# Kernel tuning notes

Measured on AMD Instinct MI355X. Metric: run time of the kernel, lower is better.

The kernel has to match this reference:

```python
"""Hybrid bidirectional encoder trunk (Hymba-style parallel head groups).

Each of DEPTH layers:
  h = RMSNorm(x); P = h @ W_in  (one combined projection, columns partitioned as
  [q | k | v | B | C | u])
  attention head group : 2-D neighbourhood attention over the token grid
      (row = t // GRID_W, col = t % GRID_W), window min(8, ROWS) x 16 clamped to the
      grid, QK RMS-norm, learned per-head 2-D relative position bias.
  conv channel group   : y = B * conv3_centred(C * u)  (depthwise width-3).
  per-head / per-group output RMS norm, concat, one output projection W_out, residual.
  x = x + SwiGLU(RMSNorm(x)).
Inputs : x_prompt (BATCH, SEQ, D_MODEL), x_sample (DEC_BATCH, DEC_SEQ, D_MODEL),
         per-layer weights stacked on a leading DEPTH axis.
Outputs: (y_prompt (BATCH, SEQ, D_MODEL), y_sample (DEC_BATCH, DEC_SEQ, D_MODEL)).
"""
import jax, jax.numpy as jnp
from jax import lax
import numpy as np

D_MODEL = 2048
BATCH = 2
SEQ = 16384
DEPTH = 4
DEC_BATCH = 2
DEC_SEQ = 8192

GRID_W = 64
ATTN_WIDTH = D_MODEL // 2
CONV_WIDTH = D_MODEL - ATTN_WIDTH
N_HEADS = 8
HEAD_DIM = ATTN_WIDTH // N_HEADS
CONV_GROUPS = 8
CONV_K = 3
WIN_ROWS = 8
WIN_COLS = 16
COL_BLOCK = 16
COL_BAND = 32
D_FF = -(-8 * D_MODEL // (3 * 256)) * 256
IN_WIDTH = 3 * ATTN_WIDTH + 3 * CONV_WIDTH
EPS = 1e-6
NEG_INF = -1e30


def rms_norm(x, g):
    xf = x.astype(jnp.float32)
    y = xf * lax.rsqrt(jnp.mean(xf * xf, axis=-1, keepdims=True) + EPS)
    return (y * g.astype(jnp.float32)).astype(x.dtype)


def group_rms_norm(x, g, n_groups):
    shp = x.shape
    xg = x.reshape(shp[:-1] + (n_groups, shp[-1] // n_groups)).astype(jnp.float32)
    y = xg * lax.rsqrt(jnp.mean(xg * xg, axis=-1, keepdims=True) + EPS)
    return (y.reshape(shp) * g.astype(jnp.float32)).astype(x.dtype)


def short_conv(u, w):
    pad = (CONV_K - 1) // 2
    L = u.shape[1]
    up = jnp.pad(u, ((0, 0), (pad, CONV_K - 1 - pad), (0, 0)))
    out = up[:, 0:L] * w[0]
    for j in range(1, CONV_K):
        out = out + up[:, j:j + L] * w[j]
    return out


def neighbourhood_attention(q, k, v, rpb):
    b, L, h, dh = q.shape
    rows = L // GRID_W
    kr = min(WIN_ROWS, rows)
    n_cb = GRID_W // COL_BLOCK
    qg = q.reshape(b, rows, GRID_W, h, dh)
    kg = k.reshape(b, rows, GRID_W, h, dh)
    vg = v.reshape(b, rows, GRID_W, h, dh)

    qcol = np.arange(GRID_W)
    col_start = np.clip(qcol - WIN_COLS // 2, 0, GRID_W - WIN_COLS).reshape(n_cb, COL_BLOCK)
    band_start = np.clip(np.arange(n_cb) * COL_BLOCK - (COL_BAND - COL_BLOCK) // 2,
                         0, GRID_W - COL_BAND)
    band_cols = band_start[:, None] + np.arange(COL_BAND)
    qcols_blk = qcol.reshape(n_cb, COL_BLOCK)
    kc = band_cols[:, None, :]
    cs = col_start[:, :, None]
    col_valid = (kc >= cs) & (kc < cs + WIN_COLS)
    rel_c_idx = np.clip(kc - qcols_blk[:, :, None] + WIN_COLS - 1, 0, 2 * WIN_COLS - 2)
    col_mask = jnp.where(jnp.asarray(col_valid), 0.0, NEG_INF).astype(jnp.float32)
    rpb_c = rpb.astype(jnp.float32)[:, :, rel_c_idx] + col_mask
    scale = HEAD_DIM ** -0.5

    def row_step(r):
        r0 = jnp.clip(r - WIN_ROWS // 2, 0, rows - kr)
        q_r = lax.dynamic_index_in_dim(qg, r, axis=1, keepdims=False)
        k_r = lax.dynamic_slice_in_dim(kg, r0, kr, axis=1)
        v_r = lax.dynamic_slice_in_dim(vg, r0, kr, axis=1)
        k_band = k_r[:, :, band_cols]
        v_band = v_r[:, :, band_cols]
        q_blk = q_r.reshape(b, n_cb, COL_BLOCK, h, dh)
        s = jnp.einsum('bnqhd,brnkhd->bhnqrk', q_blk, k_band,
                       preferred_element_type=jnp.float32) * scale
        rel_r = r0 + jnp.arange(kr) - r + WIN_ROWS - 1
        bias = jnp.take(rpb_c, rel_r, axis=1)
        s = s + bias.transpose(0, 2, 3, 1, 4)[None]
        p = jax.nn.softmax(s.reshape(b, h, n_cb, COL_BLOCK, kr * COL_BAND), axis=-1)
        p = p.reshape(s.shape).astype(v.dtype)
        o = jnp.einsum('bhnqrk,brnkhd->bnqhd', p, v_band)
        return o.reshape(b, GRID_W, h, dh)

    out = lax.map(row_step, jnp.arange(rows))
    return out.transpose(1, 0, 2, 3, 4).reshape(b, L, h, dh)


def encoder_layer(x, norm1, w_in, q_gain, k_gain, rpb, conv_w, attn_out_gain,
                  conv_out_gain, w_out, norm2, w_gate, w_up, w_down):
    b, L, _ = x.shape
    hn = rms_norm(x, norm1)
    proj = hn @ w_in
    a = ATTN_WIDTH
    c = CONV_WIDTH
    q = proj[..., 0:a].reshape(b, L, N_HEADS, HEAD_DIM)
    k = proj[..., a:2 * a].reshape(b, L, N_HEADS, HEAD_DIM)
    v = proj[..., 2 * a:3 * a].reshape(b, L, N_HEADS, HEAD_DIM)
    gate_b = proj[..., 3 * a:3 * a + c]
    gate_c = proj[..., 3 * a + c:3 * a + 2 * c]
    u = proj[..., 3 * a + 2 * c:3 * a + 3 * c]
    q = rms_norm(q, q_gain)
    k = rms_norm(k, k_gain)
    attn = neighbourhood_attention(q, k, v, rpb).reshape(b, L, a)
    attn = group_rms_norm(attn, attn_out_gain, N_HEADS)
    conv = gate_b * short_conv(gate_c * u, conv_w)
    conv = group_rms_norm(conv, conv_out_gain, CONV_GROUPS)
    x = x + jnp.concatenate([attn, conv], axis=-1) @ w_out
    hn2 = rms_norm(x, norm2)
    x = x + (jax.nn.silu(hn2 @ w_gate) * (hn2 @ w_up)) @ w_down
    return x


def setup_inputs(seed: int = 0) -> dict:
    key = jax.random.key(seed)
    ks = jax.random.split(key, 16)
    f32 = jnp.float32
    nrm = lambda k, shape, s: jax.random.normal(k, shape, f32) * s
    return {
        "x_prompt": nrm(ks[0], (BATCH, SEQ, D_MODEL), 1.0),
        "x_sample": nrm(ks[1], (DEC_BATCH, DEC_SEQ, D_MODEL), 1.0),
        "norm1": 1.0 + nrm(ks[2], (DEPTH, D_MODEL), 0.05),
        "w_in": nrm(ks[3], (DEPTH, D_MODEL, IN_WIDTH), D_MODEL ** -0.5),
        "q_gain": 1.0 + nrm(ks[4], (DEPTH, HEAD_DIM), 0.05),
        "k_gain": 1.0 + nrm(ks[5], (DEPTH, HEAD_DIM), 0.05),
        "rpb": nrm(ks[6], (DEPTH, N_HEADS, 2 * WIN_ROWS - 1, 2 * WIN_COLS - 1), 0.5),
        "conv_w": nrm(ks[7], (DEPTH, CONV_K, CONV_WIDTH), CONV_K ** -0.5),
        "attn_out_gain": 1.0 + nrm(ks[8], (DEPTH, ATTN_WIDTH), 0.05),
        "conv_out_gain": 1.0 + nrm(ks[9], (DEPTH, CONV_WIDTH), 0.05),
        "w_out": nrm(ks[10], (DEPTH, D_MODEL, D_MODEL), D_MODEL ** -0.5),
        "norm2": 1.0 + nrm(ks[11], (DEPTH, D_MODEL), 0.05),
        "w_gate": nrm(ks[12], (DEPTH, D_MODEL, D_FF), D_MODEL ** -0.5),
        "w_up": nrm(ks[13], (DEPTH, D_MODEL, D_FF), D_MODEL ** -0.5),
        "w_down": nrm(ks[14], (DEPTH, D_FF, D_MODEL), D_FF ** -0.5),
    }


def reference(x_prompt, x_sample, norm1, w_in, q_gain, k_gain, rpb, conv_w,
              attn_out_gain, conv_out_gain, w_out, norm2, w_gate, w_up, w_down):
    y_prompt = x_prompt
    y_sample = x_sample
    for i in range(DEPTH):
        y_prompt = encoder_layer(y_prompt, norm1[i], w_in[i], q_gain[i], k_gain[i], rpb[i],
                                 conv_w[i], attn_out_gain[i], conv_out_gain[i], w_out[i],
                                 norm2[i], w_gate[i], w_up[i], w_down[i])
        y_sample = encoder_layer(y_sample, norm1[i], w_in[i], q_gain[i], k_gain[i], rpb[i],
                                 conv_w[i], attn_out_gain[i], conv_out_gain[i], w_out[i],
                                 norm2[i], w_gate[i], w_up[i], w_down[i])
    return (y_prompt, y_sample)
```

## Files before the change

### kernel.hip

```cpp
#include <hip/hip_runtime.h>
#include <cstdio>
#include <cstdint>

__device__ __forceinline__ int tid_of(int wv) { asm volatile("" : "+s"(wv)); unsigned z = 0u; asm volatile("" : "+v"(z));
    return (wv << 6) | (int)__builtin_amdgcn_mbcnt_hi(~0u, __builtin_amdgcn_mbcnt_lo(~0u, z)); }
namespace pg8 {
#define PG8_LAS __attribute__((address_space(3)))
typedef unsigned short bf16_t;
typedef short bf16x8 __attribute__((ext_vector_type(8)));
typedef float f32x4 __attribute__((ext_vector_type(4)));
typedef unsigned u32x4 __attribute__((ext_vector_type(4)));
constexpr int BM = 256, BK = 64, HALF = 128, HTB = HALF * BK * 2  , STAGE_BYTES = 8 * HTB, NXCD = 8, WGM = 4;

__host__ __device__ __forceinline__ int lds_byte(int r, int c) { const int st = (r >> 4) * 2 + (c >> 5), rr = r & 15, cc = c & 31, ob = rr * 64 + cc * 2; return st * 1024 + (ob ^ (((ob >> 9) & 1) << 5)); }
__host__ __device__ __forceinline__ void stage_rc(int b, int& R, int& C) { const int st = b / 1024, sb = b % 1024, swz = sb ^ (((sb >> 9) & 1) << 5); R = (st >> 1) * 16 + swz / 64; C = (st & 1) * 32 + (swz % 64) / 2; }
__host__ __device__ __forceinline__ int perm32(int rho) { const int n = rho >> 4, i = rho & 15; return 8 * (i >> 2) + 4 * n + (i & 3); }

struct Unit { int pm, pn; };
struct Gemm { const bf16_t* A; const bf16_t* Bt; int M, N, K; };

struct StaticOrder {
    int nM, nN, nwg, G, c;
    __host__ __device__ void init(int M, int N, int G_, int c_) { nM = M / BM; nN = N / BM; nwg = nM * nN; G = G_; c = c_; }
    __host__ __device__ bool next(int i, Unit& u) const {
        const long L = (long)i * G + c; if (L >= nwg) return false;
        int wgid = (int)L; { const int q = nwg / NXCD, r = nwg % NXCD, xcd = wgid % NXCD, off = wgid / NXCD; wgid = (xcd < r ? xcd * (q + 1) : r * (q + 1) + (xcd - r) * q) + off; }
        const int nig = WGM * nN, gid = wgid / nig, fm = gid * WGM, gsz = (nM - fm) < WGM ? (nM - fm) : WGM;
        u.pm = fm + ((wgid % nig) % gsz); u.pn = (wgid % nig) / gsz; return true;
    }
    __device__ __forceinline__ void a_ready(const Unit&) const {}
    __device__ __forceinline__ void done(const Unit&) const {}
    __device__ __forceinline__ void tail(int, int, int) const {}
};

struct StealOrder {
    StaticOrder so; int S0, ntail; unsigned* ctr; PG8_LAS volatile int* slot;
    __device__ void init(int M, int N, int G_, int c_, int S0_, unsigned* ctr_, PG8_LAS volatile int* slot_) { so.init(M, N, G_, c_); S0 = S0_; ctr = ctr_; slot = slot_; ntail = so.nwg - S0_ * G_; }
    __device__ __forceinline__ bool unit_of(int wgid, Unit& u) const {
        const int nig = WGM * so.nN, gid = wgid / nig, fm = gid * WGM, gsz = (so.nM - fm) < WGM ? (so.nM - fm) : WGM;
        u.pm = fm + ((wgid % nig) % gsz); u.pn = (wgid % nig) / gsz; return true; }
    __device__ __forceinline__ bool next(int i, Unit& u) const {
        if (i < S0) return so.next(i, u);
        const int w = __builtin_amdgcn_readfirstlane(slot[i & 1]); if (w < 0) return false;
        return unit_of(w, u);
    }
    __device__ __forceinline__ void a_ready(const Unit&) const {}
    __device__ __forceinline__ void done(const Unit&) const {}
    __device__ __forceinline__ void tail(int i, int wid, int lane) const {
        if (i + 2 < S0 || wid != 0) return;
        if (lane == 0) {
            const unsigned t = __hip_atomic_fetch_add(ctr, 1u, __ATOMIC_RELAXED, __HIP_MEMORY_SCOPE_AGENT);
            int w = -1;
            if ((int)t < ntail) { const int q = so.nwg / NXCD, per = ntail / NXCD, xcd = (int)t % NXCD, v = (int)t / NXCD; w = xcd * q + (q - per) + v; }
            slot[i & 1] = w;
        }
        asm volatile("s_waitcnt lgkmcnt(0)" ::: "memory");
    }
};

__device__ __forceinline__ unsigned cvt_pk_bf16(float lo, float hi) { unsigned r; asm volatile("v_cvt_pk_bf16_f32 %0, %1, %2" : "=v"(r) : "v"(lo), "v"(hi)); return r; }

constexpr float RMS_EPS = 1e-6f;
__device__ __forceinline__ float rsvq(float x) { return rsqrtf(x); }

__device__ __forceinline__ void load_rows8(const float* p, int row0, float (&v)[2][4]) {
#pragma unroll
    for (int ai = 0; ai < 2; ++ai)
#pragma unroll
        for (int m = 0; m < 4; ++m) v[ai][m] = p[row0 + ai * HALF + m * 16];
    asm volatile("" : "+v"(v[0][0]), "+v"(v[0][1]), "+v"(v[0][2]), "+v"(v[0][3]), "+v"(v[1][0]), "+v"(v[1][1]), "+v"(v[1][2]), "+v"(v[1][3]));
}

typedef int i32x4 __attribute__((ext_vector_type(4)));
__device__ __forceinline__ f32x4 tof4(const f32x4& a) { return a; }
__device__ __forceinline__ f32x4 tof4(const i32x4& a) { return (f32x4){(float)a[0], (float)a[1], (float)a[2], (float)a[3]}; }
struct EpiInProj {
    static constexpr bool PERM = true, AFTER_DRAIN = false;
    bf16_t* P; const float* rs1; const float* qg; const float* kg; PG8_LAS float* tab; const float* sbc;
    template <class AccT>
    __device__ __forceinline__ void operator()(const AccT (&acc)[2][2][4][2], const Unit& u, int wr, int wc, int fr, int fq) const {
        const int row0 = u.pm * BM + wr * 64 + fr, col0 = u.pn * BM + wc * 32 + 8 * fq;
        const bool isq = u.pn < 4, isqk = u.pn < 8;
        f32x4 cs[2][2];
#pragma unroll
        for (int bj = 0; bj < 2; ++bj)
#pragma unroll
            for (int n = 0; n < 2; ++n) cs[bj][n] = sbc ? *(const f32x4*)(sbc + col0 + bj * HALF + 4 * n) : (f32x4){1.f, 1.f, 1.f, 1.f};
        if (isqk) {
            float cf[8];
            { const int d0 = wc * 32 + 8 * fq; const float* gp = isq ? qg : kg; const float sc = isq ? 0.08838834764831845f * 1.4426950408889634f : 1.0f;
#pragma unroll
              for (int j = 0; j < 8; ++j) cf[j] = gp[d0 + j] * sc; }
            float rsv[2][4]; load_rows8(rs1, row0, rsv);
#pragma unroll
            for (int ai = 0; ai < 2; ++ai)
#pragma unroll
                for (int m = 0; m < 4; ++m) {
                    const int rl = ai * HALF + wr * 64 + m * 16 + fr;
                    const float rs = rsv[ai][m];
#pragma unroll
                    for (int bj = 0; bj < 2; ++bj) {
                        const f32x4 v0 = tof4(acc[ai][bj][m][0]) * (cs[bj][0] * rs), v1 = tof4(acc[ai][bj][m][1]) * (cs[bj][1] * rs);
                        float s = (v0[0] * v0[0] + v0[1] * v0[1]) + (v0[2] * v0[2] + v0[3] * v0[3]) + (v1[0] * v1[0] + v1[1] * v1[1]) + (v1[2] * v1[2] + v1[3] * v1[3]);
                        s += __shfl_xor(s, 16); s += __shfl_xor(s, 32);
                        if (fq == 0) tab[rl * 8 + bj * 4 + wc] = s;
                    }
                }
            asm volatile("s_waitcnt lgkmcnt(0)" ::: "memory"); __builtin_amdgcn_s_barrier(); asm volatile("" ::: "memory");
#pragma unroll
            for (int ai = 0; ai < 2; ++ai)
#pragma unroll
                for (int m = 0; m < 4; ++m) {
                    const int rl = ai * HALF + wr * 64 + m * 16 + fr;
                    bf16_t* rowp = P + (size_t)(u.pm * BM + rl) * 5120 + col0;
#pragma unroll
                    for (int bj = 0; bj < 2; ++bj) {
                        const f32x4 t = *(const PG8_LAS f32x4*)(tab + rl * 8 + bj * 4);
                        const float rn = rsvq(((t[0] + t[1]) + (t[2] + t[3])) * (1.0f / 128.0f) + RMS_EPS) * rsv[ai][m];
                        const f32x4 v0 = tof4(acc[ai][bj][m][0]) * (cs[bj][0] * rn), v1 = tof4(acc[ai][bj][m][1]) * (cs[bj][1] * rn);
                        u32x4 w; w.x = cvt_pk_bf16(v0[0] * cf[0], v0[1] * cf[1]); w.y = cvt_pk_bf16(v0[2] * cf[2], v0[3] * cf[3]);
                        w.z = cvt_pk_bf16(v1[0] * cf[4], v1[1] * cf[5]); w.w = cvt_pk_bf16(v1[2] * cf[6], v1[3] * cf[7]);
                        *(u32x4*)(rowp + bj * HALF) = w;
                    }
                }
        } else if (u.pn >= 16) {
            float rsv[2][4]; load_rows8(rs1, row0, rsv);
            const f32x4 cp0 = cs[0][0] * cs[1][0], cp1 = cs[0][1] * cs[1][1];
            bf16_t* cup = P + 4096 + (u.pn - 16) * HALF + wc * 32 + 8 * fq;
#pragma unroll
            for (int ai = 0; ai < 2; ++ai)
#pragma unroll
                for (int m = 0; m < 4; ++m) {
                    const int r = row0 + ai * HALF + m * 16;
                    const float rs2 = rsv[ai][m] * rsv[ai][m];
                    const f32x4 v0 = tof4(acc[ai][0][m][0]) * tof4(acc[ai][1][m][0]) * (cp0 * rs2), v1 = tof4(acc[ai][0][m][1]) * tof4(acc[ai][1][m][1]) * (cp1 * rs2);
                    u32x4 w; w.x = cvt_pk_bf16(v0[0], v0[1]); w.y = cvt_pk_bf16(v0[2], v0[3]); w.z = cvt_pk_bf16(v1[0], v1[1]); w.w = cvt_pk_bf16(v1[2], v1[3]);
                    *(u32x4*)(cup + (size_t)r * 5120) = w;
// ... 480 lines not shown
#pragma unroll
      for (int i = 0; i < 32; ++i) { const int kk = 2 * i + (lane >> 5); tv[i] = W[(size_t)(k0 + kk) * N + n0 + (lane & 31)]; }
#pragma unroll
      for (int i = 0; i < 32; ++i) { const int kk = 2 * i + (lane >> 5); float v = tv[i]; if (gain) v *= gain[k0 + kk]; scr[kk * 33 + (lane & 31)] = v; } }
    LDS_WAIT(); asm volatile("" ::: "memory");
    const int n = lane >> 1, half = lane & 1;
    const float cm = __builtin_bit_cast(float, cmax[out_row0 + n]), inv = cm > 0.f ? 127.0f / cm : 0.f;
    const LAS float* s = scr + (32 * half) * 33 + n;
    float vv[32];
#pragma unroll
    for (int j = 0; j < 32; ++j) vv[j] = s[j * 33];
    if (ROT) { wht_regs<32>(vv);
#pragma unroll
        for (int j = 0; j < 32; ++j) vv[j] *= (1.0f / 32.0f); }
    unsigned w[8];
#pragma unroll
    for (int j = 0; j < 8; ++j) w[j] = q8x4(vv[4 * j], vv[4 * j + 1], vv[4 * j + 2], vv[4 * j + 3], inv);
    GAS v4u* dst = (GAS v4u*)(W8 + (size_t)(out_row0 + n) * K + k0 + 32 * half);
    dst[0] = (v4u){w[0], w[1], w[2], w[3]}; dst[1] = (v4u){w[4], w[5], w[6], w[7]};
    LDS_WAIT(); asm volatile("" ::: "memory");
}

__device__ __forceinline__ void pa_colmax(Frame& F, const float* w_gate, const float* w_up, const float* norm2, unsigned* cmax, const float* w_down, unsigned* cmaxd, const float* w_out, const float* aog, const float* cog, unsigned* cmaxo, const float* w_in, const float* norm1, unsigned* cmaxi) {
    const int gw = F.vcu * NWAVES + F.wave, NGW = F.G * NWAVES;
    constexpr int NB = FF / 64, PER_MAT = (D / 64) * NB, NITEMS = DEPTH * 2 * PER_MAT;
    for (int it = gw; it < NITEMS; it += NGW) {
        const int layer = it / (2 * PER_MAT), r0 = it - layer * 2 * PER_MAT, isup = r0 / PER_MAT, r = r0 - isup * PER_MAT, kb = r / NB, nb = r - kb * NB;
        const float* Wp = (isup ? w_up : w_gate) + (size_t)layer * D * FF + (size_t)(64 * kb) * FF + 64 * nb + F.lane;
        const float* gp = norm2 + layer * D + 64 * kb;
        float mx = 0.f;
#pragma unroll 32
        for (int k = 0; k < 64; ++k) mx = fmaxf(mx, fabsf(Wp[(size_t)k * FF] * gp[k]));
        const int n = 64 * nb + F.lane, row = n + (n / 128) * 128 + isup * 128;
        atomicMax(cmax + layer * NGU + row, __builtin_bit_cast(unsigned, mx));
    }
    constexpr int NBD = D / 64, PER_D = (FF / 64) * NBD, NITEMS_D = DEPTH * PER_D;
    for (int it = gw; it < NITEMS_D; it += NGW) {
        const int layer = it / PER_D, r = it - layer * PER_D, kb = r / NBD, nb = r - kb * NBD;
        const float* Wp = w_down + (size_t)layer * FF * D + (size_t)(64 * kb) * D + 64 * nb + F.lane;
        float mx = 0.f;
#pragma unroll
        for (int hb = 0; hb < 2; ++hb) { float vv[32];
#pragma unroll
            for (int k = 0; k < 32; ++k) vv[k] = Wp[(size_t)(32 * hb + k) * D];
            wht_regs<32>(vv);
#pragma unroll
            for (int k = 0; k < 32; ++k) mx = fmaxf(mx, fabsf(vv[k] * (1.0f / 32.0f))); }
        atomicMax(cmaxd + layer * D + 64 * nb + F.lane, __builtin_bit_cast(unsigned, mx));
    }
    constexpr int PER_O = (D / 64) * NBD, NITEMS_O = DEPTH * PER_O;
    for (int it = gw; it < NITEMS_O; it += NGW) {
        const int layer = it / PER_O, r = it - layer * PER_O, kb = r / NBD, nb = r - kb * NBD;
        const float* Wp = w_out + (size_t)layer * D * D + (size_t)(64 * kb) * D + 64 * nb + F.lane;
        const float* gp = (64 * kb < AW) ? aog + layer * AW + 64 * kb : cog + layer * AW + 64 * kb - AW;
        float mx = 0.f;
#pragma unroll
        for (int hb = 0; hb < 2; ++hb) { float vv[32];
#pragma unroll
            for (int k = 0; k < 32; ++k) vv[k] = Wp[(size_t)(32 * hb + k) * D] * gp[32 * hb + k];
            wht_regs<32>(vv);
#pragma unroll
            for (int k = 0; k < 32; ++k) mx = fmaxf(mx, fabsf(vv[k] * (1.0f / 32.0f))); }
        atomicMax(cmaxo + layer * D + 64 * nb + F.lane, __builtin_bit_cast(unsigned, mx));
    }
    constexpr int NBI = NIN / 64, PER_I = (D / 64) * NBI;
    for (int it = gw; it < (DEPTH - P1I8_FROM) * PER_I; it += NGW) {
        const int layer = P1I8_FROM + it / PER_I, r = it % PER_I, kb = r / NBI, nb = r - kb * NBI;
        const float* Wp = w_in + (size_t)layer * D * NIN + (size_t)(64 * kb) * NIN + 64 * nb + F.lane;
        const float* gp = norm1 + layer * D + 64 * kb;
        float mx = 0.f;
#pragma unroll 32
        for (int k = 0; k < 64; ++k) mx = fmaxf(mx, fabsf(Wp[(size_t)k * NIN] * gp[k]));
        atomicMax(cmaxi + layer * NIN + in_dst_col(64 * nb + F.lane), __builtin_bit_cast(unsigned, mx));
    }
}

struct LayerW { const float *norm1, *w_in, *qg, *kg, *rpb, *conv_w, *aog, *cog, *w_out, *norm2, *w_gate, *w_up, *w_down; };

__device__ __forceinline__ void p0_weights(Frame& F, const LayerW& W, bf16* Win_t, signed char* Wout8, signed char* Wgu8, signed char* Wd8, const unsigned* cmax, float* sb, const unsigned* cmaxd, const unsigned* cmaxo, const bool yi8, const unsigned* cmaxi, const bool xi8, const int part) {
    LAS float* scr = (LAS float*)(F.lds + RING_OFF + F.wave * 16384);
    const int gw = F.vcu * NWAVES + F.wave, NGW = F.G * NWAVES;
    constexpr int I_IN = (D / 64) * (NIN / 32), I_OUT = (D / 64) * (D / 32), I_G = (D / 64) * (FF / 32), I_D = (FF / 64) * (D / 32);
    constexpr int NITEMS = I_IN + I_OUT + 2 * I_G + I_D, NA = I_IN + I_OUT + 2 * I_G;
    const int it_lo = (part == 3) ? NA : 0, it_hi = (part == 1) ? NA : (part == 2 ? 0 : NITEMS);
    for (int it = it_lo + gw; it < it_hi; it += NGW) {
        int r = it;
        if (r < I_IN) { const int nblk = NIN / 32, kb = r / nblk, nb = r % nblk; if (xi8) p0_q8_item<false>(W.w_in, D, NIN, (signed char*)Win_t, 64 * kb, 32 * nb, in_dst_col(32 * nb), W.norm1, cmaxi, scr, F.lane); else p0_transpose_item(W.w_in, D, NIN, Win_t, 64 * kb, 32 * nb, in_dst_col(32 * nb), W.norm1, scr, F.lane); continue; } r -= I_IN;
        if (r < I_OUT) { const int nblk = D / 32, kb = r / nblk, nb = r % nblk; if (yi8) p0_q8_item<true>(W.w_out, D, D, Wout8, 64 * kb, 32 * nb, 32 * nb, (64 * kb < AW) ? W.aog : W.cog - AW, cmaxo, scr, F.lane); else p0_transpose_item(W.w_out, D, D, (bf16*)Wout8, 64 * kb, 32 * nb, 32 * nb, nullptr, scr, F.lane); continue; } r -= I_OUT;
        if (r < I_G) { const int nblk = FF / 32, kb = r / nblk, nb = r % nblk, n0 = 32 * nb; p0_q8_item<false>(W.w_gate, D, FF, Wgu8, 64 * kb, n0, n0 + (n0 / 128) * 128, W.norm2, cmax, scr, F.lane); continue; } r -= I_G;
        if (r < I_G) { const int nblk = FF / 32, kb = r / nblk, nb = r % nblk, n0 = 32 * nb; p0_q8_item<false>(W.w_up, D, FF, Wgu8, 64 * kb, n0, n0 + (n0 / 128) * 128 + 128, W.norm2, cmax, scr, F.lane); continue; } r -= I_G;
        { const int nblk = D / 32, kb = r / nblk, nb = r % nblk; p0_q8_item<true>(W.w_down, FF, D, Wd8, 64 * kb, 32 * nb, 32 * nb, nullptr, cmaxd, scr, F.lane); }
    }
    if (part == 1 || part == 3) return;
    if (xi8) for (int i = F.vcu * 512 + F.tid; i < NIN; i += F.G * 512) sb[NGU + 2 * D + i] = __builtin_bit_cast(float, cmaxi[i]) * (1.0f / 127.0f);
    for (int i = F.vcu * 512 + F.tid; i < NGU + 2 * D; i += F.G * 512) sb[i] = __builtin_bit_cast(float, i < NGU ? cmax[i] : (i < NGU + D ? cmaxd[i - NGU] : cmaxo[i - NGU - D])) * (1.0f / 127.0f);
}

__device__ __forceinline__ void p0_x(Frame& F, const float* xp, const float* xs, float* out, bf16* XB, float* ss0) {
    const int gw = F.vcu * NWAVES + F.wave, NGW = F.G * NWAVES;
    for (int m0 = gw; m0 < M; m0 += 2 * NGW) {
        f32x4 v[2][8];
#pragma unroll
        for (int rr = 0; rr < 2; ++rr) { const int m = m0 + rr * NGW;
            const float* src = (m < M_P) ? xp + (size_t)m * D : xs + (size_t)(m - M_P) * D;
            const GAS f32x4* xr = (const GAS f32x4*)src + F.lane;
#pragma unroll
            for (int j = 0; j < 8; ++j) v[rr][j] = xr[64 * j]; }
#pragma unroll
        for (int rr = 0; rr < 2; ++rr) { const int m = m0 + rr * NGW;
            GAS v2u* brow = (GAS v2u*)(XB + (size_t)m * D) + F.lane;
            float s = 0.f;
#pragma unroll
            for (int j = 0; j < 8; ++j) { const f32x4 w = v[rr][j]; s += (w.x * w.x + w.y * w.y) + (w.z * w.z + w.w * w.w);
                v2u b; b.x = pk2(w.x, w.y); b.y = pk2(w.z, w.w); brow[64 * j] = b; }
            s = wave_sum(s);
            if (F.lane == 0) ss0[m] = rsqrtf(s * (1.0f / 2048.0f) + 1e-6f); }
    }
}

__device__ __forceinline__ void reduce_rs(Frame& F, const float* SSP, float* rs) {
    for (int r = F.vcu * 512 + F.tid; r < M; r += F.G * 512) {
        float s = 0.f;
#pragma unroll 8
        for (int j = 0; j < 32; ++j) s += SSP[(size_t)j * M + r];
        rs[r] = rsqrtf(s * (1.0f / 2048.0f) + 1e-6f);
    }
}

__device__ __forceinline__ void r_quant(Frame& F, const float* SSP, const bf16* XB, signed char* XQ, float* rs2, float* rowf) {
    const int gw = F.vcu * NWAVES + F.wave, NGW = F.G * NWAVES, lane = F.lane;
    constexpr int RB = 4;
    for (int m0 = gw; m0 < M; m0 += RB * NGW) {
        v4u v[RB][4];
#pragma unroll
        for (int rr = 0; rr < RB; ++rr) { const int m = m0 + rr * NGW; const bool ok = m < M; const int mc = ok ? m : gw;
            const GAS v4u* xr = (const GAS v4u*)(XB + (size_t)mc * D) + lane;
#pragma unroll
            for (int j = 0; j < 4; ++j) v[rr][j] = xr[64 * j]; }
#pragma unroll
        for (int rr = 0; rr < RB; ++rr) { const int m = m0 + rr * NGW; if (m >= M) break;
            float f[4][8]; float mx = 0.f, sq = 0.f;
#pragma unroll
            for (int j = 0; j < 4; ++j) { f[j][0] = bflo(v[rr][j].x); f[j][1] = bfhi(v[rr][j].x); f[j][2] = bflo(v[rr][j].y); f[j][3] = bfhi(v[rr][j].y); f[j][4] = bflo(v[rr][j].z); f[j][5] = bfhi(v[rr][j].z); f[j][6] = bflo(v[rr][j].w); f[j][7] = bfhi(v[rr][j].w);
#pragma unroll
                for (int e = 0; e < 8; ++e) { mx = fmaxf(mx, fabsf(f[j][e])); sq += f[j][e] * f[j][e]; } }
            mx = wave_max(mx);
            const float rstd = rsqrtf(wave_sum(sq) * (1.0f / 2048.0f) + 1e-6f);
            const float inv = mx > 0.f ? 127.0f / mx : 0.f;
            GAS v2u* qr = (GAS v2u*)(XQ + (size_t)m * D) + lane;
#pragma unroll
            for (int j = 0; j < 4; ++j) qr[64 * j] = (v2u){q8x4(f[j][0], f[j][1], f[j][2], f[j][3], inv), q8x4(f[j][4], f[j][5], f[j][6], f[j][7], inv)};
            if (lane == 0) { rs2[m] = rstd; rowf[m] = mx * (1.0f / 127.0f) * rstd; }
        }
    }
}

__device__ __forceinline__ void h_quant_row(const v4u (&v)[11], const int m, const int lane, const float s1, const float s2, signed char* H8, float* hs) {
    float f[11][8]; float mx = 0.f;
#pragma unroll
    for (int j = 0; j < 11; ++j) {
        f[j][0] = bflo(v[j].x); f[j][1] = bfhi(v[j].x); f[j][2] = bflo(v[j].y); f[j][3] = bfhi(v[j].y); f[j][4] = bflo(v[j].z); f[j][5] = bfhi(v[j].z); f[j][6] = bflo(v[j].w); f[j][7] = bfhi(v[j].w);
        wht_regs<8>(f[j]);
#pragma unroll
        for (int e = 0; e < 8; ++e) { const float p = dpp_xor1(f[j][e]); f[j][e] = fmaf(f[j][e], s1, p); }
#pragma unroll
        for (int e = 0; e < 8; ++e) { const float p = dpp_xor2(f[j][e]); f[j][e] = fmaf(f[j][e], s2, p); mx = fmaxf(mx, fabsf(f[j][e])); }
    }
    mx = wave_max(mx);
    const float inv = mx > 0.f ? 127.0f / mx : 0.f;
    GAS v2u* qr = (GAS v2u*)(H8 + (size_t)m * FF) + lane;
#pragma unroll
    for (int j = 0; j < 11; ++j) qr[64 * j] = (v2u){q8x4(f[j][0], f[j][1], f[j][2], f[j][3], inv), q8x4(f[j][4], f[j][5], f[j][6], f[j][7], inv)};
    if (lane == 0) hs[m] = mx * (1.0f / 127.0f);
}
__device__ __forceinline__ void h_quant(Frame& F, const bf16* H, signed char* H8, float* hs) {
    const int gw = F.vcu * NWAVES + F.wave, NGW = F.G * NWAVES, lane = F.lane;
// ... 238 lines not shown
#pragma unroll
        for (int i = 0; i < 4; ++i) {
            const float bv[8] = {bflo(bb[i].x), bfhi(bb[i].x), bflo(bb[i].y), bfhi(bb[i].y), bflo(bb[i].z), bfhi(bb[i].z), bflo(bb[i].w), bfhi(bb[i].w)};
            float y[8]; float s = 0.f;
#pragma unroll
            for (int e = 0; e < 8; ++e) { y[e] = bv[e] * (w[0][e] * cu[i][e] + w[1][e] * cu[i + 1][e] + w[2][e] * cu[i + 2][e]); s += y[e] * y[e]; }
            s += __shfl_xor(s, 1); s += __shfl_xor(s, 2); s += __shfl_xor(s, 4); s += __shfl_xor(s, 8);
            const float rn = rsqrtf(s * (1.0f / 128.0f) + 1e-6f);
            if (!yi8) { v4u o; o.x = pk2(y[0] * rn * gn[0], y[1] * rn * gn[1]); o.y = pk2(y[2] * rn * gn[2], y[3] * rn * gn[3]); o.z = pk2(y[4] * rn * gn[4], y[5] * rn * gn[5]); o.w = pk2(y[6] * rn * gn[6], y[7] * rn * gn[7]);
                *(GAS v4u*)((bf16*)Y + (size_t)(t0 + i) * D + AW + ch) = o; continue; }
#pragma unroll
            for (int e = 0; e < 8; ++e) y[e] *= rn;
            wht_regs<8>(y);
#pragma unroll
            for (int e = 0; e < 8; ++e) { float v = y[e]; float p = dpp_xor1(v); v = fmaf(v, s1, p); p = dpp_xor2(v); y[e] = fmaf(v, s2, p); }
            *(GAS v2u*)(Y + (size_t)(t0 + i) * D + AW + ch) = (v2u){q8x4c(y[0], y[1], y[2], y[3], YQ), q8x4c(y[4], y[5], y[6], y[7], YQ)};
        }
    };
    constexpr int NI = M / 2;
    v4u ca[6], ba[4], cb[6], bq[4];
    if (gw < NI) CV_LOAD(ca, ba, gw);
    for (int it = gw; it < NI; it += 2 * NGW) {
        const int i1 = it + NGW, i2 = i1 + NGW;
        if (i1 < NI) CV_LOAD(cb, bq, i1);
        compute(ca, ba, it);
        if (i1 >= NI) break;
        if (i2 < NI) CV_LOAD(ca, ba, i2);
        compute(cb, bq, i1);
    }
#undef CV_LOAD
}

struct Args { const float* in[15]; float* out; unsigned char* ws; int ph_lo, ph_hi, li, pad; };
constexpr int PH_PER_LAYER = 8, N_PHASES = 1 + DEPTH * PH_PER_LAYER;
typedef __attribute__((address_space(4))) const unsigned long long kau64;
__device__ __forceinline__ kau64* karg() { kau64* p = (kau64*)__builtin_amdgcn_kernarg_segment_ptr(); asm volatile("" : "+s"(p)); return p; }
#define KA_IN(ka, i) ((const float*)(const GAS float*)(ka)[i])
#define KA_OUT(ka) ((float*)(GAS float*)(ka)[15])
#define KA_WS(ka) ((unsigned char*)(GAS unsigned char*)(ka)[16])
#define KA_LO(ka) ((int)(unsigned)((ka)[17] & 0xffffffffull))
#define KA_HI(ka) ((int)(unsigned)((ka)[17] >> 32))

__device__ __forceinline__ int opaque_bx() { int bx = blockIdx.x; asm volatile("" : "+s"(bx)); return bx; }
__device__ __forceinline__ Frame make_frame(LAS unsigned char* lds, const int wv) {
    Frame F; F.lds = lds; F.MISC = (volatile LAS unsigned*)(lds + MISC_OFF);
    { int t_ = tid_of(wv); asm volatile("" : "+v"(t_)); F.tid = t_; } F.lane = F.tid & 63; F.wave = __builtin_amdgcn_readfirstlane(F.tid >> 6);
    F.G = gridDim.x; { int bx = blockIdx.x; asm volatile("" : "+s"(bx)); F.vcu = (F.G % 8 == 0) ? (bx % 8) * (F.G / 8) + bx / 8 : bx; }
    F.ctl = nullptr; return F;
}
__device__ __forceinline__ LayerW make_lw(kau64* ka, int layer) {
    LayerW W;
    W.norm1 = KA_IN(ka, 2) + (size_t)layer * D; W.w_in = KA_IN(ka, 3) + (size_t)layer * D * NIN; W.qg = KA_IN(ka, 4) + layer * HD; W.kg = KA_IN(ka, 5) + layer * HD;
    W.rpb = KA_IN(ka, 6) + (size_t)layer * NH * 15 * 31; W.conv_w = KA_IN(ka, 7) + (size_t)layer * 3 * AW; W.aog = KA_IN(ka, 8) + layer * AW; W.cog = KA_IN(ka, 9) + layer * AW;
    W.w_out = KA_IN(ka, 10) + (size_t)layer * D * D; W.norm2 = KA_IN(ka, 11) + (size_t)layer * D;
    W.w_gate = KA_IN(ka, 12) + (size_t)layer * D * FF; W.w_up = KA_IN(ka, 13) + (size_t)layer * D * FF; W.w_down = KA_IN(ka, 14) + (size_t)layer * FF * D;
    return W;
}
__device__ __forceinline__ void seam(LAS unsigned char* lds, int k, const int wv) {
    kau64* ka = karg();
    if (!(KA_LO(ka) <= k + 1 && k + 1 < KA_HI(ka))) return;
    XcdBarrier b; b.bar = (unsigned*)(KA_WS(ka) + WS_CTL) + CW_BAR; b.x = xb_xcc_id(); b.st = (volatile LAS unsigned*)(lds + MISC_OFF) + 8;
    xcd_barrier(b, wv);
}
__device__ __forceinline__ bool in_range(int k) { kau64* ka = karg(); return KA_LO(ka) <= k && k < KA_HI(ka); }

__global__ void __launch_bounds__(NWAVES * 64, 2) enc_fwd(Args args) {
    extern __shared__ __attribute__((aligned(16))) unsigned char lds_raw[];
    LAS unsigned char* lds = (LAS unsigned char*)lds_raw;
    const int wv = __builtin_amdgcn_readfirstlane((int)threadIdx.x >> 6);
    for (int u = tid_of(wv); u < (LDS_BYTES - LDSCTL_OFF) / 4; u += NWAVES * 64) ((LAS unsigned*)(lds + LDSCTL_OFF))[u] = 0u;
    __syncthreads();
    { kau64* ka = karg(); (void)xcd_barrier_post((unsigned*)(KA_WS(ka) + WS_CTL) + CW_BAR, (volatile LAS unsigned*)(lds + MISC_OFF) + 8, wv); }

    if (in_range(0)) {
        kau64* ka = karg(); unsigned char* ws = KA_WS(ka); Frame F = make_frame(lds, wv);
        for (int rep = 0; rep < DUPN(32); ++rep) pa_colmax(F, KA_IN(ka, 12), KA_IN(ka, 13), KA_IN(ka, 11), (unsigned*)(ws + WS_CMAX), KA_IN(ka, 14), (unsigned*)(ws + WS_CMAXD), KA_IN(ka, 10), KA_IN(ka, 8), KA_IN(ka, 9), (unsigned*)(ws + WS_CMAXO), KA_IN(ka, 3), KA_IN(ka, 2), (unsigned*)(ws + WS_CMAXI));
        __syncthreads();
        seam(lds, 0, wv);
    }
    for (int layer = 0; layer < DEPTH; ++layer) {
        const int pb = 1 + layer * PH_PER_LAYER;
        if (in_range(pb + 0)) {
            kau64* ka = karg(); unsigned char* ws = KA_WS(ka); Frame F = make_frame(lds, wv); const LayerW W = make_lw(ka, layer);
            if (layer == 0) p0_weights(F, W, (bf16*)(ws + WS_WIN), (signed char*)(ws + WS_WOUT), (signed char*)(ws + WS_WGU), (signed char*)(ws + WS_WD), (const unsigned*)(ws + WS_CMAX) + layer * NGU, (float*)(ws + WS_SB), (const unsigned*)(ws + WS_CMAXD) + layer * D, (const unsigned*)(ws + WS_CMAXO) + layer * D, layer >= P3I8_FROM, (const unsigned*)(ws + WS_CMAXI) + layer * NIN, layer >= P1I8_FROM, 1);
            p0_weights(F, W, (bf16*)(ws + WS_WIN), (signed char*)(ws + WS_WOUT), (signed char*)(ws + WS_WGU), (signed char*)(ws + WS_WD), (const unsigned*)(ws + WS_CMAX) + layer * NGU, (float*)(ws + WS_SB), (const unsigned*)(ws + WS_CMAXD) + layer * D, (const unsigned*)(ws + WS_CMAXO) + layer * D, layer >= P3I8_FROM, (const unsigned*)(ws + WS_CMAXI) + layer * NIN, layer >= P1I8_FROM, 2);
            if (layer == 0) p0_x(F, KA_IN(ka, 0), KA_IN(ka, 1), KA_OUT(ka), (bf16*)(ws + WS_XB), (float*)(ws + WS_RS));
            else if (layer >= P1I8_FROM) r_quant(F, (const float*)(ws + WS_SSP), (const bf16*)(ws + WS_XB), (signed char*)(ws + WS_XQ), (float*)(ws + WS_RS), (float*)(ws + WS_RS) + 4 * M);
            else reduce_rs(F, (const float*)(ws + WS_SSP), (float*)(ws + WS_RS));
            __syncthreads();
            seam(lds, pb + 0, wv);
        }
        if (in_range(pb + 1)) {
            kau64* ka = karg(); unsigned char* ws = KA_WS(ka);
            if (layer >= P1I8_FROM && P1I8_FROM > 0) {
            pg8::Gemm g{(const bf16*)(ws + WS_XQ), (const bf16*)(ws + WS_WIN), M, NIN, D / 2}; pg8::StaticOrder S; S.init(M, NIN, (int)gridDim.x, opaque_bx());
            pg8::EpiInProj E{(bf16*)(ws + WS_P), (const float*)(ws + WS_RS) + 4 * M, KA_IN(ka, 4) + layer * HD, KA_IN(ka, 5) + layer * HD, (LAS float*)(lds + QKTAB_OFF), (const float*)(ws + WS_SB) + NGU + 2 * D};
            pg8::gemm_phase<pg8::EpiInProj, pg8::StaticOrder, PG8_ALIGN, PG8_SP2, true>(lds + RING_OFF, g, S, E, wv);
            } else {
            pg8::Gemm g{(const bf16*)(ws + WS_XB), (const bf16*)(ws + WS_WIN), M, NIN, D}; pg8::StaticOrder S; S.init(M, NIN, (int)gridDim.x, opaque_bx());
            pg8::EpiInProj E{(bf16*)(ws + WS_P), (const float*)(ws + WS_RS), KA_IN(ka, 4) + layer * HD, KA_IN(ka, 5) + layer * HD, (LAS float*)(lds + QKTAB_OFF), nullptr};
            for (int rep = 0; rep < DUPN(8); ++rep) pg8::gemm_phase<pg8::EpiInProj, pg8::StaticOrder, PG8_ALIGN, PG8_SP2>(lds + RING_OFF, g, S, E, wv);
            }
            { Frame F = make_frame(lds, wv); const LayerW W = make_lw(ka, layer);
              p0_weights(F, W, (bf16*)(ws + WS_WIN), (signed char*)(ws + WS_WOUT), (signed char*)(ws + WS_WGU), (signed char*)(ws + WS_WD), (const unsigned*)(ws + WS_CMAX) + layer * NGU, (float*)(ws + WS_SB), (const unsigned*)(ws + WS_CMAXD) + layer * D, (const unsigned*)(ws + WS_CMAXO) + layer * D, layer >= P3I8_FROM, (const unsigned*)(ws + WS_CMAXI) + layer * NIN, layer >= P1I8_FROM, 3);
              __syncthreads(); }
            seam(lds, pb + 1, wv);
        }
        if (in_range(pb + 2)) {
            kau64* ka = karg(); unsigned char* ws = KA_WS(ka); Frame F = make_frame(lds, wv);
            for (int rep = 0; rep < DUPN(64); ++rep) att::attention(lds, (const bf16*)(ws + WS_P), (signed char*)(ws + WS_Y), KA_IN(ka, 6) + (size_t)layer * NH * 15 * 31, KA_IN(ka, 8) + layer * AW, KA_IN(ka, 4) + layer * HD, KA_IN(ka, 5) + layer * HD, layer >= P3I8_FROM, F.vcu, wv);
            for (int rep = 0; rep < DUPN(128); ++rep) p2_conv(F, (const bf16*)(ws + WS_P), (signed char*)(ws + WS_Y), KA_IN(ka, 7) + (size_t)layer * 3 * AW, KA_IN(ka, 9) + layer * AW, layer >= P3I8_FROM);
            for (int rep = 0; rep < DUPN(2) - 1; ++rep) {
            att::attention(lds, (const bf16*)(ws + WS_P), (signed char*)(ws + WS_Y), KA_IN(ka, 6) + (size_t)layer * NH * 15 * 31, KA_IN(ka, 8) + layer * AW, KA_IN(ka, 4) + layer * HD, KA_IN(ka, 5) + layer * HD, layer >= P3I8_FROM, F.vcu, wv);
            p2_conv(F, (const bf16*)(ws + WS_P), (signed char*)(ws + WS_Y), KA_IN(ka, 7) + (size_t)layer * 3 * AW, KA_IN(ka, 9) + layer * AW, layer >= P3I8_FROM);
            __syncthreads(); }
            __syncthreads();
            seam(lds, pb + 2, wv);
        }
        if (in_range(pb + 3)) {
            kau64* ka = karg(); unsigned char* ws = KA_WS(ka);
            if (layer >= P3I8_FROM) {
            pg8::Gemm g{(const bf16*)(ws + WS_Y), (const bf16*)(ws + WS_WOUT), M, D, D / 2}; pg8::StaticOrder S; S.init(M, D, (int)gridDim.x, opaque_bx());
            pg8::EpiResidI8 E{nullptr, (bf16*)(ws + WS_XB), nullptr, nullptr, (const float*)(ws + WS_SB) + NGU + D, YS};
            pg8::gemm_phase<pg8::EpiResidI8, pg8::StaticOrder, PG8_ALIGN, PG8_SP2, true>(lds + RING_OFF, g, S, E, wv);
            } else {
            pg8::Gemm g{(const bf16*)(ws + WS_Y), (const bf16*)(ws + WS_WOUT), M, D, D}; pg8::StaticOrder S; S.init(M, D, (int)gridDim.x, opaque_bx());
            pg8::EpiResid E{nullptr, (bf16*)(ws + WS_XB), nullptr};
            pg8::gemm_phase<pg8::EpiResid, pg8::StaticOrder, PG8_ALIGN, PG8_SP2>(lds + RING_OFF, g, S, E, wv);
            }
            seam(lds, pb + 3, wv);
        }
        if (in_range(pb + 4)) {
            kau64* ka = karg(); unsigned char* ws = KA_WS(ka); Frame F = make_frame(lds, wv);
            for (int rep = 0; rep < DUPN(4); ++rep) r_quant(F, (const float*)(ws + WS_SSP), (const bf16*)(ws + WS_XB), (signed char*)(ws + WS_XQ), (float*)(ws + WS_RS) + M, (float*)(ws + WS_RS) + 2 * M);
            __syncthreads();
            seam(lds, pb + 4, wv);
        }
        if (in_range(pb + 5)) {
            kau64* ka = karg(); unsigned char* ws = KA_WS(ka);
            pg8::Gemm g{(const bf16*)(ws + WS_XQ), (const bf16*)(ws + WS_WGU), M, NGU, D / 2};
            pg8::StealOrder S; S.init(M, NGU, (int)gridDim.x, opaque_bx(), P4_STATIC_STEPS, (unsigned*)(ws + WS_CTL) + CW_STEAL + 64 * layer, (volatile LAS int*)(lds + LDSCTL_OFF + 512));
            pg8::EpiGateUpI8 E{(bf16*)(ws + WS_H), (const float*)(ws + WS_RS) + 2 * M, (const float*)(ws + WS_SB)};
            pg8::gemm_phase<pg8::EpiGateUpI8, pg8::StealOrder, PG8_ALIGN, PG8_SP2, true>(lds + RING_OFF, g, S, E, wv);
            seam(lds, pb + 5, wv);
        }
        if (in_range(pb + 6)) {
            kau64* ka = karg(); unsigned char* ws = KA_WS(ka); Frame F = make_frame(lds, wv);
            h_quant(F, (const bf16*)(ws + WS_H), (signed char*)(ws + WS_H8), (float*)(ws + WS_RS) + 3 * M);
            __syncthreads();
            seam(lds, pb + 6, wv);
        }
        if (in_range(pb + 7)) {
            kau64* ka = karg(); unsigned char* ws = KA_WS(ka); const bool lastl = (layer == DEPTH - 1);
            pg8::Gemm g{(const bf16*)(ws + WS_H8), (const bf16*)(ws + WS_WD), M, D, FF / 2}; pg8::StaticOrder S; S.init(M, D, (int)gridDim.x, opaque_bx());
            pg8::EpiResidI8 E{lastl ? KA_OUT(ka) : nullptr, (bf16*)(ws + WS_XB), (layer + 1 < P1I8_FROM) ? (float*)(ws + WS_SSP) : nullptr, (const float*)(ws + WS_RS) + 3 * M, (const float*)(ws + WS_SB) + NGU, 0.f};
            pg8::gemm_phase<pg8::EpiResidI8, pg8::StaticOrder, PG8_ALIGN, PG8_SP2, true>(lds + RING_OFF, g, S, E, wv);
            if (!lastl) { Frame F = make_frame(lds, wv); const LayerW Wn = make_lw(ka, layer + 1);
                p0_weights(F, Wn, (bf16*)(ws + WS_WIN), (signed char*)(ws + WS_WOUT), (signed char*)(ws + WS_WGU), (signed char*)(ws + WS_WD), (const unsigned*)(ws + WS_CMAX) + (layer + 1) * NGU, (float*)(ws + WS_SB), (const unsigned*)(ws + WS_CMAXD) + (layer + 1) * D, (const unsigned*)(ws + WS_CMAXO) + (layer + 1) * D, layer + 1 >= P3I8_FROM, (const unsigned*)(ws + WS_CMAXI) + (layer + 1) * NIN, layer + 1 >= P1I8_FROM, 1);
                __syncthreads();
                seam(lds, pb + 7, wv); }
        }
    }
    { kau64* ka = karg();
      if (KA_HI(ka) == N_PHASES && xb_ld((unsigned*)(KA_WS(ka) + WS_CTL) + CW_BAR + XB_TMO) != 0u) {
          float* X = KA_OUT(ka); const float q = __builtin_nanf("");
          for (size_t i = (size_t)blockIdx.x * 512 + tid_of(wv); i < (size_t)M * D / 64; i += (size_t)gridDim.x * 512) X[i * 64] = q; } }
}

extern "C" void kernel_launch(void* const* d_in, const int* in_sizes, int n_in, void* d_out, int out_size, void* d_ws, size_t ws_size, hipStream_t stream) {
    static int grid = 0;
    if (grid == 0) {
        if (n_in != 15 || out_size != M * D || ws_size < WS_END) { fprintf(stderr, "kernel_launch: unexpected shapes (n_in %d, out %d, ws %zu)\n", n_in, out_size, ws_size); grid = -1; return; }
        int dev = 0, cus = 0, per_cu = 0;
        if (hipGetDevice(&dev) != hipSuccess || hipDeviceGetAttribute(&cus, hipDeviceAttributeMultiprocessorCount, dev) != hipSuccess) { grid = -1; return; }
        if (hipFuncSetAttribute((const void*)enc_fwd, hipFuncAttributeMaxDynamicSharedMemorySize, LDS_BYTES) != hipSuccess) { fprintf(stderr, "kernel_launch: hipFuncSetAttribute failed\n"); grid = -1; return; }
        if (hipOccupancyMaxActiveBlocksPerMultiprocessor(&per_cu, (const void*)enc_fwd, NWAVES * 64, LDS_BYTES) != hipSuccess || per_cu < 1) { fprintf(stderr, "kernel_launch: occupancy query says %d\n", per_cu); }
        (void)hipGetLastError();
        grid = cus;
    }
    if (grid < 0) return;
    if (hipMemsetAsync((char*)d_ws, 0, ZERO_BYTES, stream) != hipSuccess) { fprintf(stderr, "kernel_launch: memset failed\n"); return; }
    Args a{};
    for (int i = 0; i < 15; ++i) a.in[i] = (const float*)d_in[i];
    a.out = (float*)d_out; a.ws = (unsigned char*)d_ws;
    constexpr int NL = MK_N_LAUNCHES;
    for (int li = 0; li < NL; ++li) {
        a.ph_lo = (NL == 1) ? 0 : li; a.ph_hi = (NL == 1) ? N_PHASES : li + 1; a.li = (NL == 1) ? 0 : 0; a.pad = 0;
        hipLaunchKernelGGL(enc_fwd, dim3(grid), dim3(NWAVES * 64), LDS_BYTES, stream, a);
        const hipError_t le = hipPeekAtLastError();
        if (le != hipSuccess) { fprintf(stderr, "kernel_launch: launch failed: %s\n", hipGetErrorName(le)); break; }
    }
}
```

Measured before the change: 12.14 ms.

## Use per-XCD work-steal counters with front/back claiming and consolidate weight prep

Replaces the single global atomic tail counter in the gate/up GEMM work-stealing order with per-XCD 64-bit counters. Each workgroup claims tiles from the front of its own XCD's tail range and, once that range is exhausted, steals from the back of other XCDs' ranges, tracking exhausted XCDs in an LDS mask. This aims to cut atomic contention and keep tiles on the XCD that owns their cache. Separately, the deferred part-3 weight preparation that ran after the in-projection GEMM is moved into the layer-start phase, so all of that layer's weight prep runs before the GEMM instead of being split around it.

```diff
diff --git a/kernel.hip b/kernel.hip
--- a/kernel.hip
+++ b/kernel.hip
@@ -34,8 +34,8 @@
 };
 
 struct StealOrder {
-    StaticOrder so; int S0, ntail; unsigned* ctr; PG8_LAS volatile int* slot;
-    __device__ void init(int M, int N, int G_, int c_, int S0_, unsigned* ctr_, PG8_LAS volatile int* slot_) { so.init(M, N, G_, c_); S0 = S0_; ctr = ctr_; slot = slot_; ntail = so.nwg - S0_ * G_; }
+    StaticOrder so; int S0, per; unsigned long long* ctr; PG8_LAS volatile int* slot;
+    __device__ void init(int M, int N, int G_, int c_, int S0_, unsigned long long* ctr_, PG8_LAS volatile int* slot_) { so.init(M, N, G_, c_); S0 = S0_; ctr = ctr_; slot = slot_; per = (so.nwg - S0_ * G_) / NXCD; }
     __device__ __forceinline__ bool unit_of(int wgid, Unit& u) const {
         const int nig = WGM * so.nN, gid = wgid / nig, fm = gid * WGM, gsz = (so.nM - fm) < WGM ? (so.nM - fm) : WGM;
         u.pm = fm + ((wgid % nig) % gsz); u.pn = (wgid % nig) / gsz; return true; }
@@ -49,10 +49,18 @@
     __device__ __forceinline__ void tail(int i, int wid, int lane) const {
         if (i + 2 < S0 || wid != 0) return;
         if (lane == 0) {
-            const unsigned t = __hip_atomic_fetch_add(ctr, 1u, __ATOMIC_RELAXED, __HIP_MEMORY_SCOPE_AGENT);
+            const int q = so.nwg / NXCD, x = so.c % NXCD;
+            unsigned mask = (i + 2 == S0) ? 0u : (unsigned)slot[2];
             int w = -1;
-            if ((int)t < ntail) { const int q = so.nwg / NXCD, per = ntail / NXCD, xcd = (int)t % NXCD, v = (int)t / NXCD; w = xcd * q + (q - per) + v; }
-            slot[i & 1] = w;
+            for (int j = 0; j < NXCD && w < 0; ++j) {
+                const int y = (x + j) % NXCD;
+                if ((mask >> y) & 1u) continue;
+                const unsigned long long old = __hip_atomic_fetch_add(ctr + 32 * y, j == 0 ? 1ull : (1ull << 32), __ATOMIC_RELAXED, __HIP_MEMORY_SCOPE_AGENT);
+                const int f = (int)(unsigned)(old & 0xffffffffull), b = (int)(unsigned)(old >> 32);
+                if (f + b < per) w = y * q + (q - per) + (j == 0 ? f : per - 1 - b);
+                else mask |= 1u << y;
+            }
+            slot[2] = (int)mask; slot[i & 1] = w;
         }
         asm volatile("s_waitcnt lgkmcnt(0)" ::: "memory");
     }
@@ -699,7 +707,7 @@
     const int gw = F.vcu * NWAVES + F.wave, NGW = F.G * NWAVES;
     constexpr int I_IN = (D / 64) * (NIN / 32), I_OUT = (D / 64) * (D / 32), I_G = (D / 64) * (FF / 32), I_D = (FF / 64) * (D / 32);
     constexpr int NITEMS = I_IN + I_OUT + 2 * I_G + I_D, NA = I_IN + I_OUT + 2 * I_G;
-    const int it_lo = (part == 3) ? NA : 0, it_hi = (part == 1) ? NA : (part == 2 ? 0 : NITEMS);
+    const int it_lo = (part == 2) ? NA : 0, it_hi = (part == 1) ? NA : NITEMS;
     for (int it = it_lo + gw; it < it_hi; it += NGW) {
         int r = it;
         if (r < I_IN) { const int nblk = NIN / 32, kb = r / nblk, nb = r % nblk; if (xi8) p0_q8_item<false>(W.w_in, D, NIN, (signed char*)Win_t, 64 * kb, 32 * nb, in_dst_col(32 * nb), W.norm1, cmaxi, scr, F.lane); else p0_transpose_item(W.w_in, D, NIN, Win_t, 64 * kb, 32 * nb, in_dst_col(32 * nb), W.norm1, scr, F.lane); continue; } r -= I_IN;
@@ -708,7 +716,7 @@
         if (r < I_G) { const int nblk = FF / 32, kb = r / nblk, nb = r % nblk, n0 = 32 * nb; p0_q8_item<false>(W.w_up, D, FF, Wgu8, 64 * kb, n0, n0 + (n0 / 128) * 128 + 128, W.norm2, cmax, scr, F.lane); continue; } r -= I_G;
         { const int nblk = D / 32, kb = r / nblk, nb = r % nblk; p0_q8_item<true>(W.w_down, FF, D, Wd8, 64 * kb, 32 * nb, 32 * nb, nullptr, cmaxd, scr, F.lane); }
     }
-    if (part == 1 || part == 3) return;
+    if (part == 1) return;
     if (xi8) for (int i = F.vcu * 512 + F.tid; i < NIN; i += F.G * 512) sb[NGU + 2 * D + i] = __builtin_bit_cast(float, cmaxi[i]) * (1.0f / 127.0f);
     for (int i = F.vcu * 512 + F.tid; i < NGU + 2 * D; i += F.G * 512) sb[i] = __builtin_bit_cast(float, i < NGU ? cmax[i] : (i < NGU + D ? cmaxd[i - NGU] : cmaxo[i - NGU - D])) * (1.0f / 127.0f);
 }
@@ -1113,8 +1121,7 @@
         const int pb = 1 + layer * PH_PER_LAYER;
         if (in_range(pb + 0)) {
             kau64* ka = karg(); unsigned char* ws = KA_WS(ka); Frame F = make_frame(lds, wv); const LayerW W = make_lw(ka, layer);
-            if (layer == 0) p0_weights(F, W, (bf16*)(ws + WS_WIN), (signed char*)(ws + WS_WOUT), (signed char*)(ws + WS_WGU), (signed char*)(ws + WS_WD), (const unsigned*)(ws + WS_CMAX) + layer * NGU, (float*)(ws + WS_SB), (const unsigned*)(ws + WS_CMAXD) + layer * D, (const unsigned*)(ws + WS_CMAXO) + layer * D, layer >= P3I8_FROM, (const unsigned*)(ws + WS_CMAXI) + layer * NIN, layer >= P1I8_FROM, 1);
-            p0_weights(F, W, (bf16*)(ws + WS_WIN), (signed char*)(ws + WS_WOUT), (signed char*)(ws + WS_WGU), (signed char*)(ws + WS_WD), (const unsigned*)(ws + WS_CMAX) + layer * NGU, (float*)(ws + WS_SB), (const unsigned*)(ws + WS_CMAXD) + layer * D, (const unsigned*)(ws + WS_CMAXO) + layer * D, layer >= P3I8_FROM, (const unsigned*)(ws + WS_CMAXI) + layer * NIN, layer >= P1I8_FROM, 2);
+            for (int rep = 0; rep < DUPN(1); ++rep) p0_weights(F, W, (bf16*)(ws + WS_WIN), (signed char*)(ws + WS_WOUT), (signed char*)(ws + WS_WGU), (signed char*)(ws + WS_WD), (const unsigned*)(ws + WS_CMAX) + layer * NGU, (float*)(ws + WS_SB), (const unsigned*)(ws + WS_CMAXD) + layer * D, (const unsigned*)(ws + WS_CMAXO) + layer * D, layer >= P3I8_FROM, (const unsigned*)(ws + WS_CMAXI) + layer * NIN, layer >= P1I8_FROM, layer == 0 ? 0 : 2);
             if (layer == 0) p0_x(F, KA_IN(ka, 0), KA_IN(ka, 1), KA_OUT(ka), (bf16*)(ws + WS_XB), (float*)(ws + WS_RS));
             else if (layer >= P1I8_FROM) r_quant(F, (const float*)(ws + WS_SSP), (const bf16*)(ws + WS_XB), (signed char*)(ws + WS_XQ), (float*)(ws + WS_RS), (float*)(ws + WS_RS) + 4 * M);
             else reduce_rs(F, (const float*)(ws + WS_SSP), (float*)(ws + WS_RS));
@@ -1132,9 +1139,6 @@
             pg8::EpiInProj E{(bf16*)(ws + WS_P), (const float*)(ws + WS_RS), KA_IN(ka, 4) + layer * HD, KA_IN(ka, 5) + layer * HD, (LAS float*)(lds + QKTAB_OFF), nullptr};
             for (int rep = 0; rep < DUPN(8); ++rep) pg8::gemm_phase<pg8::EpiInProj, pg8::StaticOrder, PG8_ALIGN, PG8_SP2>(lds + RING_OFF, g, S, E, wv);
             }
-            { Frame F = make_frame(lds, wv); const LayerW W = make_lw(ka, layer);
-              p0_weights(F, W, (bf16*)(ws + WS_WIN), (signed char*)(ws + WS_WOUT), (signed char*)(ws + WS_WGU), (signed char*)(ws + WS_WD), (const unsigned*)(ws + WS_CMAX) + layer * NGU, (float*)(ws + WS_SB), (const unsigned*)(ws + WS_CMAXD) + layer * D, (const unsigned*)(ws + WS_CMAXO) + layer * D, layer >= P3I8_FROM, (const unsigned*)(ws + WS_CMAXI) + layer * NIN, layer >= P1I8_FROM, 3);
-              __syncthreads(); }
             seam(lds, pb + 1, wv);
         }
         if (in_range(pb + 2)) {
@@ -1170,7 +1174,7 @@
         if (in_range(pb + 5)) {
             kau64* ka = karg(); unsigned char* ws = KA_WS(ka);
             pg8::Gemm g{(const bf16*)(ws + WS_XQ), (const bf16*)(ws + WS_WGU), M, NGU, D / 2};
-            pg8::StealOrder S; S.init(M, NGU, (int)gridDim.x, opaque_bx(), P4_STATIC_STEPS, (unsigned*)(ws + WS_CTL) + CW_STEAL + 64 * layer, (volatile LAS int*)(lds + LDSCTL_OFF + 512));
+            pg8::StealOrder S; S.init(M, NGU, (int)gridDim.x, opaque_bx(), P4_STATIC_STEPS, (unsigned long long*)((unsigned*)(ws + WS_CTL) + CW_STEAL + 512 * layer), (volatile LAS int*)(lds + LDSCTL_OFF + 512));
             pg8::EpiGateUpI8 E{(bf16*)(ws + WS_H), (const float*)(ws + WS_RS) + 2 * M, (const float*)(ws + WS_SB)};
             pg8::gemm_phase<pg8::EpiGateUpI8, pg8::StealOrder, PG8_ALIGN, PG8_SP2, true>(lds + RING_OFF, g, S, E, wv);
             seam(lds, pb + 5, wv);
```

Result: no change. 12.07 ms (-0.6%).
